# Kernel optimization log

Hardware: AMD Instinct MI355X
Metric: run time of the kernel (lower is better)

## Reference

```python
import math
import jax
import jax.numpy as jnp
from jax import lax
import numpy as np

D_MODEL = 2048
BATCH = 4
SEQ = 2048
DEPTH = 4
DEC_BATCH = 128
DEC_SEQ = 1

D_MIX = 2 * D_MODEL
BRANCH = D_MIX // 4
CONV_W = 4
EPS = 1e-6
TINY = 1e-30

HG_HEADS = 8
HG_DK = 128
HG_DV = BRANCH // HG_HEADS
HG_FDIM = HG_HEADS * HG_DK
HG_CHUNK = 16

RG_BLOCKS = 8
RG_BW = BRANCH // RG_BLOCKS
RG_C = 8.0

GLA_HEADS = 4
GLA_KDIM = BRANCH // 2
GLA_DK = GLA_KDIM // GLA_HEADS
GLA_DV = BRANCH // GLA_HEADS
GLA_RANK = 16
GLA_TAU = 16.0
GLA_CHUNK = 16

SSD_HEADDIM = 64
SSD_HEADS = BRANCH // SSD_HEADDIM
SSD_GROUPS = 2
SSD_DSTATE = 128
SSD_CONV_DIM = BRANCH + 2 * SSD_GROUPS * SSD_DSTATE
SSD_CHUNK = 64

IN_SIZES = (HG_FDIM, HG_FDIM, BRANCH, BRANCH,
            BRANCH, BRANCH,
            GLA_KDIM, GLA_KDIM, BRANCH, BRANCH, GLA_RANK,
            BRANCH, SSD_CONV_DIM, SSD_HEADS)
N_IN = sum(IN_SIZES)
IN_SPLIT_POINTS = tuple(int(v) for v in np.cumsum(IN_SIZES)[:-1])


def rmsnorm(x, w):
    xf = x.astype(jnp.float32)
    y = xf * lax.rsqrt(jnp.mean(xf * xf, axis=-1, keepdims=True) + EPS)
    return (y * w.astype(jnp.float32)).astype(x.dtype)


def group_rmsnorm(x, w, groups):
    shp = x.shape
    xg = x.astype(jnp.float32).reshape(shp[:-1] + (groups, shp[-1] // groups))
    xg = xg * lax.rsqrt(jnp.mean(xg * xg, axis=-1, keepdims=True) + EPS)
    return xg.reshape(shp) * w.astype(jnp.float32)


def pad_time(a, t_pad):
    extra = t_pad - a.shape[1]
    if extra == 0:
        return a
    widths = [(0, 0)] * a.ndim
    widths[1] = (0, extra)
    return jnp.pad(a, widths)


def causal_conv(x, buf, w, b):
    seq = x.shape[1]
    xc = jnp.concatenate([buf.astype(x.dtype), x], axis=1)
    y = xc[:, 0:seq] * w[0]
    for j in range(1, CONV_W):
        y = y + xc[:, j:j + seq] * w[j]
    return y + b, xc[:, seq:]


def chunked_gated_linear_attention(q, k, v, log_f, s0, chunk):
    bsz, seq, nh, dk = q.shape
    dv = v.shape[-1]
    c = min(chunk, seq)
    n = -(-seq // c)
    t_pad = n * c
    q, k, v, log_f = (pad_time(a, t_pad) for a in (q, k, v, log_f))
    rs = lambda a: a.reshape(bsz, n, c, nh, a.shape[-1])
    q, k, v, log_f = rs(q), rs(k), rs(v), rs(log_f)
    b = jnp.cumsum(log_f, axis=2)
    b_last = b[:, :, -1:]
    b_ref = b[:, :, c // 2:c // 2 + 1]
    q_rel = q * jnp.exp(b - b_ref)
    k_rel = k * jnp.exp(b_ref - b)
    q_in = q * jnp.exp(b)
    k_end = k * jnp.exp(b_last - b)
    causal = jnp.tril(jnp.ones((c, c), dtype=bool))
    scores = jnp.einsum('bnthk,bnshk->bnhts', q_rel, k_rel)
    scores = jnp.where(causal, scores, 0.0)
    o_intra = jnp.einsum('bnhts,bnshv->bnthv', scores, v)
    decay = jnp.exp(b_last[:, :, 0])

    def step(s, inp):
        qc, kc, vc, dc = inp
        o = jnp.einsum('bthk,bhkv->bthv', qc, s)
        s = dc[..., None] * s + jnp.einsum('bshk,bshv->bhkv', kc, vc)
        return s, o

    xs = tuple(jnp.moveaxis(a, 1, 0) for a in (q_in, k_end, v, decay))
    s_fin, o_inter = lax.scan(step, s0.astype(jnp.float32), xs)
    o = o_intra + jnp.moveaxis(o_inter, 0, 1)
    return o.reshape(bsz, t_pad, nh, dv)[:, :seq], s_fin


def ssd_chunked(x, dt, a_head, b_in, c_in, d_skip, s0, chunk):
    bsz, seq, nh, hp = x.shape
    ng, ds = b_in.shape[2], b_in.shape[3]
    r = nh // ng
    c = min(chunk, seq)
    n = -(-seq // c)
    t_pad = n * c
    x, dt, b_in, c_in = (pad_time(a, t_pad) for a in (x, dt, b_in, c_in))
    xr = x.reshape(bsz, n, c, ng, r, hp)
    dtr = dt.reshape(bsz, n, c, ng, r)
    br = b_in.reshape(bsz, n, c, ng, ds)
    cr = c_in.reshape(bsz, n, c, ng, ds)
    cum = jnp.cumsum(dtr * a_head.reshape(ng, r), axis=2)
    xdt = xr * dtr[..., None]
    causal = jnp.tril(jnp.ones((c, c), dtype=bool))[None, None, :, :, None, None]
    seg = cum[:, :, :, None] - cum[:, :, None, :]
    lmat = jnp.where(causal, jnp.exp(jnp.where(causal, seg, 0.0)), 0.0)
    cb = jnp.einsum('bctgd,bcsgd->bcgts', cr, br)
    y_intra = jnp.einsum('bcgts,bctsgr,bcsgrp->bctgrp', cb, lmat, xdt)
    dec_in = jnp.exp(cum)
    w_end = jnp.exp(cum[:, :, -1:] - cum)
    dec_chunk = jnp.exp(cum[:, :, -1])

    def step(s, inp):
        cc, di, bc, wc, xc, dc = inp
        y = jnp.einsum('btgd,btgr,bgrpd->btgrp', cc, di, s)
        s = dc[..., None, None] * s + jnp.einsum('bsgd,bsgr,bsgrp->bgrpd', bc, wc, xc)
        return s, y

    s_init = s0.astype(jnp.float32).reshape(bsz, ng, r, hp, ds)
    xs = tuple(jnp.moveaxis(a, 1, 0) for a in (cr, dec_in, br, w_end, xdt, dec_chunk))
    s_fin, y_inter = lax.scan(step, s_init, xs)
    y = y_intra + jnp.moveaxis(y_inter, 0, 1) + xr * d_skip.reshape(ng, r)[..., None]
    return y.reshape(bsz, t_pad, nh, hp)[:, :seq], s_fin.reshape(bsz, nh, hp, ds)


def _linear_combine(e1, e2):
    a1, b1 = e1
    a2, b2 = e2
    return a1 * a2, a2 * b1 + b2


def rg_lru(x, h0, w_r, b_r, w_i, b_i, lam):
    bsz, seq, width = x.shape
    xb = x.reshape(bsz, seq, RG_BLOCKS, RG_BW)
    r = jax.nn.sigmoid(jnp.einsum('btni,nij->btnj', xb, w_r) + b_r).reshape(bsz, seq, width)
    i = jax.nn.sigmoid(jnp.einsum('btni,nij->btnj', xb, w_i) + b_i).reshape(bsz, seq, width)
    log_a = -RG_C * r * jax.nn.softplus(-lam.astype(jnp.float32))
    a = jnp.exp(log_a)
    u = jnp.sqrt(jnp.maximum(-jnp.expm1(2.0 * log_a), 0.0)) * (i * x)
    u = u.at[:, 0].add(a[:, 0] * h0.astype(jnp.float32))
    _, h = lax.associative_scan(_linear_combine, (a, u), axis=1)
    return h, h[:, -1]


def hybrid_layer(x, s_hg, s_rg, s_rgc, s_gla, s_ssd, s_ssdc, lb,
                 rms_w, w_in, hg_norm, rg_conv_w, rg_conv_b, rg_w_r, rg_b_r,
                 rg_w_i, rg_b_i, rg_lambda, gla_w_up, gla_b_up, gla_norm,
                 ssd_conv_w, ssd_conv_b, ssd_dt_bias, ssd_a_log, ssd_d, ssd_norm, w_out):
    bsz, seq, _ = x.shape
    silu = jax.nn.silu
    heads = lambda a, nh: a.reshape(bsz, seq, nh, a.shape[-1] // nh)
    h = rmsnorm(x, rms_w)
    proj = jnp.einsum('btd,de->bte', h, w_in).astype(jnp.float32)
    (hg_q, hg_f, hg_i, hg_g, rg_x, rg_g, gl_q, gl_k, gl_v, gl_g, gl_a,
     ss_z, ss_xbc, ss_dt) = jnp.split(proj, IN_SPLIT_POINTS, axis=-1)

    lb = lb.astype(jnp.float32)
    f_gate = lb + (1.0 - lb) * jax.nn.sigmoid(hg_f)
    log_f = jnp.log(jnp.maximum(f_gate, TINY))
    k_hg = (1.0 - lb) * jax.nn.sigmoid(-hg_f)
    o_hg, s_hg_new = chunked_gated_linear_attention(
        heads(silu(hg_q), HG_HEADS), heads(k_hg, HG_HEADS), heads(hg_i, HG_HEADS),
        heads(log_f, HG_HEADS), s_hg, HG_CHUNK)
    y_hg = group_rmsnorm(o_hg.reshape(bsz, seq, BRANCH), hg_norm, HG_HEADS) * silu(hg_g)

    rg_xc, s_rgc_new = causal_conv(rg_x, s_rgc, rg_conv_w, rg_conv_b)
    h_rg, s_rg_new = rg_lru(rg_xc, s_rg, rg_w_r, rg_b_r, rg_w_i, rg_b_i, rg_lambda)
    y_rg = h_rg * silu(rg_g)

    log_a = jax.nn.log_sigmoid(jnp.einsum('btr,rk->btk', gl_a, gla_w_up) + gla_b_up) / GLA_TAU
    o_gl, s_gla_new = chunked_gated_linear_attention(
        heads(gl_q * GLA_DK ** -0.5, GLA_HEADS), heads(gl_k, GLA_HEADS), heads(gl_v, GLA_HEADS),
        heads(log_a, GLA_HEADS), s_gla, GLA_CHUNK)
    y_gl = group_rmsnorm(o_gl.reshape(bsz, seq, BRANCH), gla_norm, GLA_HEADS) * silu(gl_g)

    xbc, s_ssdc_new = causal_conv(ss_xbc, s_ssdc, ssd_conv_w, ssd_conv_b)
    xbc = silu(xbc)
    ss_x, ss_b, ss_c = jnp.split(xbc, (BRANCH, BRANCH + SSD_GROUPS * SSD_DSTATE), axis=-1)
    dt = jax.nn.softplus(ss_dt + ssd_dt_bias)
    a_head = -jnp.exp(ssd_a_log.astype(jnp.float32))
    y_ss, s_ssd_new = ssd_chunked(heads(ss_x, SSD_HEADS), dt, a_head, heads(ss_b, SSD_GROUPS),
                                  heads(ss_c, SSD_GROUPS), ssd_d, s_ssd, SSD_CHUNK)
    y_ss = group_rmsnorm(y_ss.reshape(bsz, seq, BRANCH) * silu(ss_z), ssd_norm, SSD_GROUPS)

    mix = jnp.concatenate([y_hg, y_rg, y_gl, y_ss], axis=-1).astype(w_out.dtype)
    x = x + jnp.einsum('bte,ed->btd', mix, w_out).astype(x.dtype)
    return x, (s_hg_new, s_rg_new, s_rgc_new, s_gla_new, s_ssd_new, s_ssdc_new)


def run_trunk(x, st_hg, st_rg, st_rgc, st_gla, st_ssd, st_ssdc, lb_all, layer_weights, rms_final):
    new = ([], [], [], [], [], [])
    for l in range(DEPTH):
        x, states = hybrid_layer(x, st_hg[l], st_rg[l], st_rgc[l], st_gla[l], st_ssd[l], st_ssdc[l],
                                 lb_all[l], *(w[l] for w in layer_weights))
        for lst, s in zip(new, states):
            lst.append(s)
    y = rmsnorm(x, rms_final)
    return y, tuple(jnp.stack(lst) for lst in new)


def setup_inputs(seed: int = 0) -> dict:
    key = jax.random.key(seed)
    ks = list(jax.random.split(key, 40))
    f32 = jnp.float32
    nrm = lambda shape, scale: scale * jax.random.normal(ks.pop(), shape, f32)
    x_prompt = nrm((BATCH, SEQ, D_MODEL), 1.0)
    x_sample = nrm((DEC_BATCH, DEC_SEQ, D_MODEL), 1.0)
# ... rest of the reference not shown
```

## Files before the change

kernel.hip:

```cpp
#include <hip/hip_runtime.h>
#include <cstdio>
#include <cstdint>

#ifndef MK_ONE_LAUNCH
#define MK_ONE_LAUNCH 1
#endif

#ifndef PROBE_LONG_REP
#define PROBE_LONG_REP 1
#endif
#ifndef PROBE_RG_REP
#define PROBE_RG_REP PROBE_LONG_REP
#endif
#ifndef PROBE_G1_NOEPI
#define PROBE_G1_NOEPI 0
#endif
#ifndef PROBE_G2
#define PROBE_G2 0
#endif
#ifndef PROBE_G1
#define PROBE_G1 1
#endif
#define LAS __attribute__((address_space(3)))
#define DI __device__ __forceinline__
// ... 431 lines not shown
        const int l = it >> 8, kb = (it >> 3) & 31, nb = it & 7, k = kb * 64 + c.lane;
        const float* wr = c.in[I_WIN] + ((size_t)l * D_MODEL + k) * N_IN + SRC_GLA; const float* up = c.in[I_GWU] + (size_t)l * 16 * 512 + nb * 64;
        const f32x4 a0 = *(const f32x4*)wr, a1 = *(const f32x4*)(wr + 4), a2 = *(const f32x4*)(wr + 8), a3 = *(const f32x4*)(wr + 12);
        const float rk = c.in[I_RMS][(size_t)l * D_MODEL + k];
        bf16_t* dst = c.win + ((size_t)l * LDP + C_GLF + nb * 64) * D_MODEL + k;
#pragma unroll 4
        for (int n = 0; n < 64; ++n) {
            const float s = a0.x * up[n] + a0.y * up[512 + n] + a0.z * up[1024 + n] + a0.w * up[1536 + n] + a1.x * up[2048 + n] + a1.y * up[2560 + n] + a1.z * up[3072 + n] + a1.w * up[3584 + n]
                          + a2.x * up[4096 + n] + a2.y * up[4608 + n] + a2.z * up[5120 + n] + a2.w * up[5632 + n] + a3.x * up[6144 + n] + a3.y * up[6656 + n] + a3.z * up[7168 + n] + a3.w * up[7680 + n];
            dst[(size_t)n * D_MODEL] = (bf16_t)f2bf(s * rk); }
    }
    for (int i = gt; i < DEPTH * 16 * D_MODEL; i += NGT) {
        const int l = i / (16 * D_MODEL), e = i % (16 * D_MODEL), n = e / D_MODEL, k = e % D_MODEL;
        c.win[((size_t)l * LDP + C_DT + n) * D_MODEL + k] = (bf16_t)f2bf(c.in[I_WIN][((size_t)l * D_MODEL + k) * N_IN + SRC_DT + n] * c.in[I_RMS][(size_t)l * D_MODEL + k]);
    }
    constexpr int PADW = (LDP - C_DT - 16) * D_MODEL * 2 / 16;
    for (int i = gt; i < DEPTH * PADW; i += NGT) { const int l = i / PADW, r = i % PADW;
        ((u32x4*)(c.win + ((size_t)l * LDP + C_DT + 16) * D_MODEL))[r] = (u32x4){0u, 0u, 0u, 0u}; }
    constexpr int PADX = (M_PAD - TT) * D_MODEL * 2 / 16;
    for (int i = gt; i < PADX; i += NGT) ((u32x4*)(c.xb + (size_t)TT * D_MODEL))[i] = (u32x4){0u, 0u, 0u, 0u};
    for (int r = gw; r < TT; r += NGW) {
        const f32x4* x4 = (const f32x4*)(r < TP ? c.in[I_XP] + (size_t)r * D_MODEL : c.in[I_XS] + (size_t)(r - TP) * D_MODEL);
        u32x2* o = (u32x2*)(c.xb + (size_t)r * D_MODEL); float s = 0.f;
#pragma unroll
        for (int j = 0; j < 8; ++j) { const f32x4 v = x4[c.lane + 64 * j]; s += (v.x * v.x + v.y * v.y) + (v.z * v.z + v.w * v.w); u32x2 p; p.x = pk2(v.x, v.y); p.y = pk2(v.z, v.w); o[c.lane + 64 * j] = p; }
        s = wave_sum(s, c.lane);
        if (c.lane == 0) c.rowsq[r] = s;
    }
    for (int i = gt; i < 1024; i += NGT) {
        const float* p = c.in[I_LB];
        const float a0 = p[i], a1 = p[1024 + i], a2 = p[2048 + i], a3 = p[3072 + i];
        const float mx = fmaxf(fmaxf(a0, a1), fmaxf(a2, a3));
        const float e0 = expf(a0 - mx), e1 = expf(a1 - mx), e2 = expf(a2 - mx), e3 = expf(a3 - mx);
        const float inv = 1.0f / (e0 + e1 + e2 + e3);
        c.lb[i] = 0.f; c.lb[1024 + i] = e1 * inv; c.lb[2048 + i] = (e1 + e2) * inv; c.lb[3072 + i] = (e1 + e2 + e3) * inv;
    }
}

DI void phase_final_norm(int wv) {
    const Ctx c = make_ctx(wv);
    const int gw = c.wg * 8 + c.wave, NGW = c.G * 8;
    const f32x4* w4 = (const f32x4*)c.in[I_RMSF];
    for (int r = gw; r < TT; r += NGW) {
        const u32x2* x2 = (const u32x2*)(c.xb + (size_t)r * D_MODEL);
        const float rstd = row_rstd(c.rowsq + DEPTH * M_PAD, r);
        f32x4* o = (f32x4*)(c.out + O_YP + (size_t)r * D_MODEL);
#pragma unroll
        for (int j = 0; j < 8; ++j) { const u32x2 p = x2[c.lane + 64 * j]; const f32x4 w = w4[c.lane + 64 * j];
            o[c.lane + 64 * j] = (f32x4){bflo(p.x) * rstd * w.x, bfhi(p.x) * rstd * w.y, bflo(p.y) * rstd * w.z, bfhi(p.y) * rstd * w.w}; }
    }
}

DI float ps4(const float* p) { return (p[0] + p[PST]) + (p[2 * PST] + p[3 * PST]); }
DI float conv1(const float* prow, float rs, int col, int ch, int nch, const float* cw, const float* cb, const float* buf) {
    return cb[ch] + cw[ch] * buf[ch] + cw[nch + ch] * buf[nch + ch] + cw[2 * nch + ch] * buf[2 * nch + ch] + cw[3 * nch + ch] * (ps4(prow + col + ch) * rs);
}
constexpr int SM_Q = 0, SM_K = 1024, SM_F = 2048, SM_V = 3072, SM_O = 4096, SM_WS = 5120, SM_PART = 5376;
DI void sample_item(const Ctx& c, int l, int s, int type) {
    LAS float* sm = (LAS float*)c.lds;
    LAS float* QS = sm + SM_Q; LAS float* KS = sm + SM_K; LAS float* FS = sm + SM_F; LAS float* VS = sm + SM_V; LAS float* OS_ = sm + SM_O; LAS float* WSUM = sm + SM_WS;
    const int tid = get_tid(c.wave), lane = tid & 63, w = c.wave;
    const float* pr = c.projs + (size_t)s * LDP; const float rs = row_rstd(c.rowsq + (size_t)l * M_PAD, TP + s);
    __syncthreads();
    if (type == 0) {
#pragma unroll
        for (int e = 0; e < 2; ++e) { const int ch = 2 * tid + e; const float qraw = (ps4(pr + C_HGQ + ch) * rs), fraw = (ps4(pr + C_HGF + ch) * rs), lbv = c.lb[(size_t)l * 1024 + ch];
            QS[ch] = silu(qraw); FS[ch] = fmaxf(lbv + (1.0f - lbv) * sigm(fraw), TINY); KS[ch] = (1.0f - lbv) * sigm(-fraw); VS[ch] = (ps4(pr + C_HGI + ch) * rs); }
    } else if (type == 1) {
#pragma unroll
        for (int e = 0; e < 2; ++e) { const int ch = 2 * tid + e; VS[ch] = (ps4(pr + C_GLV + ch) * rs);
            if (tid < 256) { QS[ch] = (ps4(pr + C_GLQ + ch) * rs) * 0.08838834764831845f; KS[ch] = (ps4(pr + C_GLK + ch) * rs);
                const float z = (ps4(pr + C_GLF + ch) * rs) + c.in[I_GBU][(size_t)l * 512 + ch]; FS[ch] = fexp(-softplus(-z) * (1.0f / 16.0f)); } }
    } else {
        const float* scw = c.in[I_SCW] + (size_t)l * 4 * 1536; const float* scb = c.in[I_SCB] + (size_t)l * 1536;
        const float* sbuf = c.in[I_SSSDC] + ((size_t)l * DEC + s) * 3 * 1536;
#pragma unroll
        for (int e = 0; e < 2; ++e) { const int ch = 2 * tid + e; VS[ch] = silu(conv1(pr, rs, C_XBC, ch, 1536, scw, scb, sbuf)); }
        if (tid < 256) { KS[tid] = silu(conv1(pr, rs, C_XBC, 1024 + tid, 1536, scw, scb, sbuf)); QS[tid] = silu(conv1(pr, rs, C_XBC, 1280 + tid, 1536, scw, scb, sbuf)); }
        if (tid < 16) { const float dt = softplus((ps4(pr + C_DT + tid) * rs) + c.in[I_DTB][l * 16 + tid]); FS[tid] = dt; FS[16 + tid] = fexp(-dt * expf(c.in[I_ALOG][l * 16 + tid])); }
    }
    __syncthreads();
    if (type < 2) {
        const int h = type == 0 ? w : (w >> 1), RS = type == 0 ? 128 : 256, voff = type == 0 ? 0 : 128 * (w & 1);
        const size_t sb = type == 0 ? (((size_t)l * DEC + s) * 8 + h) * 16384 : (((size_t)l * DEC + s) * 4 + h) * 32768;
        const float* s0 = (type == 0 ? c.in[I_SHG] : c.in[I_SGLA]) + sb; float* so = c.out + (type == 0 ? O_HG_S : O_GLA_S) + sb;
        const int vq = lane & 31, kh = lane >> 5, vb = (type == 0 ? h * 128 : h * 256 + voff) + 4 * vq, qb = h * 128;
        const f32x4 vv = *(const LAS f32x4*)(VS + vb); f32x4 o4 = (f32x4){0.f, 0.f, 0.f, 0.f};
        const int eo = kh * RS + voff + 4 * vq;
        f32x4 st[3][8];
#define SI_LOAD(bf, kb) do { _Pragma("unroll") for (int u = 0; u < 8; ++u) st[bf][u] = *(const f32x4*)(s0 + (size_t)(2 * (8 * (kb) + u)) * RS + eo); } while (0)
        SI_LOAD(0, 0); SI_LOAD(1, 1);
#pragma unroll
        for (int kb = 0; kb < 8; ++kb) {
            if (kb + 2 < 8) SI_LOAD((kb + 2) % 3, kb + 2);
#pragma unroll
            for (int u = 0; u < 8; ++u) { const int k = 2 * (8 * kb + u) + kh; const float fk = FS[qb + k], kk = KS[qb + k], qk = QS[qb + k];
                f32x4 t = st[kb % 3][u] * fk + vv * kk; o4 += t * qk; *(f32x4*)(so + (size_t)(2 * (8 * kb + u)) * RS + eo) = t; }
        }
#undef SI_LOAD
        o4.x += shx(o4.x, 32, lane); o4.y += shx(o4.y, 32, lane); o4.z += shx(o4.z, 32, lane); o4.w += shx(o4.w, 32, lane);
        if (kh == 0) *(LAS f32x4*)(OS_ + vb) = o4;
    } else {
        LAS float* PART = sm + SM_PART + w * 2304;
        const int nq = lane & 31, ph = lane >> 5, g = w >> 2;
        const f32x4 B4 = *(const LAS f32x4*)(KS + g * 128 + 4 * nq), C4 = *(const LAS f32x4*)(QS + g * 128 + 4 * nq);
        const float* s0 = c.in[I_SSSD] + (((size_t)l * DEC + s) * 16 + 2 * w) * 8192; float* so = c.out + O_SSD_S + (((size_t)l * DEC + s) * 16 + 2 * w) * 8192;
        const int eo = ph * 128 + 4 * nq;
        f32x4 st[3][8];
#define SI_LOAD(bf, kb) do { _Pragma("unroll") for (int u = 0; u < 8; ++u) st[bf][u] = *(const f32x4*)(s0 + (size_t)((kb) >> 2) * 8192 + (size_t)(2 * (8 * ((kb) & 3) + u)) * 128 + eo); } while (0)
        SI_LOAD(0, 0); SI_LOAD(1, 1);
#pragma unroll
        for (int kb = 0; kb < 8; ++kb) { const int h = 2 * w + (kb >> 2);
            if (kb + 2 < 8) SI_LOAD((kb + 2) % 3, kb + 2);
            const float dt = FS[h], dA = FS[16 + h];
#pragma unroll
            for (int u = 0; u < 8; ++u) { const int p = 2 * (8 * (kb & 3) + u) + ph; const float xv = VS[h * 64 + p] * dt;
                const f32x4 t = st[kb % 3][u] * dA + B4 * xv; *(f32x4*)(so + (size_t)(kb >> 2) * 8192 + (size_t)(2 * (8 * (kb & 3) + u)) * 128 + eo) = t;
                PART[p * 36 + nq] = (t.x * C4.x + t.y * C4.y) + (t.z * C4.z + t.w * C4.w); }
            if ((kb & 3) == 3) {
                asm volatile("s_waitcnt lgkmcnt(0)" ::: "memory");
                float o = 0.f;
#pragma unroll
                for (int q = 0; q < 8; ++q) { const f32x4 tt = *(const LAS f32x4*)(PART + lane * 36 + 4 * q); o += (tt.x + tt.y) + (tt.z + tt.w); }
                const float x = VS[h * 64 + lane], z = (ps4(pr + C_SSZ + h * 64 + lane) * rs);
                OS_[h * 64 + lane] = (o + c.in[I_SD][l * 16 + h] * x) * silu(z);
                asm volatile("s_waitcnt lgkmcnt(0)" ::: "memory"); }
        }
#undef SI_LOAD
    }
    __syncthreads();
    { const f32x2 o2 = *(const LAS f32x2*)(OS_ + 2 * tid);
// ... 301 lines not shown
    unsigned ux[11]; bf16_t gtr[16];
#define RG_LOAD(tn) do { const bf16_t* pq_ = P + (size_t)(row0 + (tn) + 8 * w) * LDP + C_RGX + n * 128 + 2 * lane; const bool first_ = ((tn) == 0 && w == 0); \
        _Pragma("unroll") for (int jx = 0; jx < 11; ++jx) ux[jx] = (first_ && jx < 3) ? 0u : *(const unsigned*)(pq_ + (ptrdiff_t)(jx - 3) * LDP); \
        const bf16_t* pg_ = P + (size_t)(row0 + (tn) + 32 * tb) * LDP; const int goff_ = 4 * hh * LDP + C_RGG + ch; \
        _Pragma("unroll") for (int i = 0; i < 16; ++i) gtr[i] = (pg_ + (size_t)((i & 3) + 8 * (i >> 2)) * LDP)[goff_]; } while (0)
    RG_LOAD(0);
    for (int ck = -(SEQ / 64) * (PROBE_RG_REP - 1); ck < SEQ / 64; ++ck) {
        if (PROBE_RG_REP > 1 && ck == 0) hcarry = 0.f;
        const int t0 = (ck & (SEQ / 64 - 1)) * 64;
#pragma unroll
        for (int i = 0; i < 8; ++i) { const int t = 8 * w + i;
            const float x0 = cb[0] + cw[0][0] * bflo(ux[i]) + cw[1][0] * bflo(ux[i + 1]) + cw[2][0] * bflo(ux[i + 2]) + cw[3][0] * bflo(ux[i + 3]);
            const float x1 = cb[1] + cw[0][1] * bfhi(ux[i]) + cw[1][1] * bfhi(ux[i + 1]) + cw[2][1] * bfhi(ux[i + 2]) + cw[3][1] * bfhi(ux[i + 3]);
            *(LAS f32x2*)(XCF + t * 128 + 2 * lane) = (f32x2){x0, x1}; *(LAS unsigned*)(L + R_XCB + t * SQ + 4 * lane) = pk2(x0, x1); }
        float gt[16];
#pragma unroll
        for (int i = 0; i < 16; ++i) gt[i] = bf1(gtr[i]);
        lds_barrier();
        if (ck + 1 < SEQ / 64) RG_LOAD(((ck + 1) & (SEQ / 64 - 1)) * 64);
        f32x16 R, I; ZERO16(R); ZERO16(I);
#pragma unroll
        for (int ks = 0; ks < 8; ++ks) { const bf16x8 a = ldfrag(L + R_XCB + (32 * tb + r) * SQ + (16 * ks + 8 * hh) * 2); R = mfma32(a, Br[ks], R); I = mfma32(a, Bi[ks], I); }
        float av[16], uv[16];
#pragma unroll
        for (int i = 0; i < 16; ++i) { const int t = 32 * tb + crow(i, hh); const float xc = XCF[t * 128 + j];
            const float e1 = fexp(fminf(-(R[i] + brv), 40.f)), e2 = fexp(fminf(-(I[i] + biv), 40.f)), p1 = 1.0f + e1, p2 = 1.0f + e2, inv = rcp(p1 * p2);
            const float rr = p2 * inv, ii = p1 * inv;
            const float la = -8.0f * rr * sp, a = fexp(la), x2 = 2.0f * la;
            const float ser = -x2 * (1.0f + 0.5f * x2 * (1.0f + 0.33333334f * x2 * (1.0f + 0.25f * x2 * (1.0f + 0.2f * x2))));
            const float om = fabsf(x2) < 0.25f ? ser : 1.0f - a * a;
            av[i] = a; uv[i] = __builtin_amdgcn_sqrtf(fmaxf(om, 0.f)) * (ii * xc); }
#pragma unroll
        for (int g = 0; g < 4; ++g) { float A = 1.f, U = 0.f;
#pragma unroll
            for (int m = 0; m < 4; ++m) { U = av[4 * g + m] * U + uv[4 * g + m]; A *= av[4 * g + m]; }
            const int gi = 8 * tb + 2 * g + hh; SUMA[gi * 128 + j] = A; SUMU[gi * 128 + j] = U; }
        lds_barrier();
        if (tid < 128) { float hc = hcarry, sa[16], su[16];
#pragma unroll
            for (int gi = 0; gi < 16; ++gi) { sa[gi] = SUMA[gi * 128 + tid]; su[gi] = SUMU[gi * 128 + tid]; }
#pragma unroll
            for (int gi = 0; gi < 16; ++gi) { HIN[gi * 128 + tid] = hc; hc = sa[gi] * hc + su[gi]; }
            hcarry = hc; }
        lds_barrier();
        { bf16_t* pm = c.mix + (size_t)(row0 + t0 + 32 * tb) * D_MIX; const int moff = 4 * hh * D_MIX + 1024 + ch;
#pragma unroll
          for (int g = 0; g < 4; ++g) { float hc = HIN[(8 * tb + 2 * g + hh) * 128 + j];
#pragma unroll
            for (int m = 0; m < 4; ++m) { const int i = 4 * g + m; hc = av[i] * hc + uv[i];
                (pm + (size_t)((i & 3) + 8 * (i >> 2)) * D_MIX)[moff] = (bf16_t)f2bf(hc * gt[i]); } } }
    }
#undef RG_LOAD
    if (tid < 128) c.out[O_RG_P + ((size_t)l * NB + b) * 1024 + n * 128 + tid] = hcarry;
}

DI void rg_sample_unit(const Ctx& c, int l, int n) {
    LAS unsigned char* L = c.lds;
    const int tid = get_tid(c.wave), lane = tid & 63, w = c.wave, r = lane & 31, hh = lane >> 5;
    const int tb = w >> 2, jb = w & 3;
    const int j = 32 * jb + r, ch = n * 128 + j;
    LAS float* XCF = (LAS float*)(L + R_XCF);
    bf16x8 Br[8], Bi[8];
    rg_load_gates(c, l, n, tid, j, hh, Br, Bi);
    const float sp = softplus(-c.in[I_LAM][l * 1024 + ch]), brv = c.in[I_BR][(l * 8 + n) * 128 + j], biv = c.in[I_BI][(l * 8 + n) * 128 + j];
    float cw[4][2], cb[2];
#pragma unroll
    for (int e = 0; e < 2; ++e) {
#pragma unroll
        for (int m = 0; m < 4; ++m) cw[m][e] = c.in[I_RCW][l * 4 * 1024 + m * 1024 + n * 128 + 2 * lane + e];
        cb[e] = c.in[I_RCB][l * 1024 + n * 128 + 2 * lane + e]; }
    for (int chunk = 0; chunk < 2; ++chunk) {
        __syncthreads();
#pragma unroll
        for (int i = 0; i < 8; ++i) { const int t = 8 * w + i, s = 64 * chunk + t;
            const float* buf = c.in[I_SRGC] + ((size_t)l * DEC + s) * 3 * 1024 + n * 128 + 2 * lane;
            const f32x2 b0 = *(const f32x2*)buf, b1 = *(const f32x2*)(buf + 1024), b2 = *(const f32x2*)(buf + 2048), xn = (f32x2){ps4(c.projs + (size_t)s * LDP + C_RGX + n * 128 + 2 * lane), ps4(c.projs + (size_t)s * LDP + C_RGX + n * 128 + 2 * lane + 1)} * row_rstd(c.rowsq + (size_t)l * M_PAD, TP + s);
            const float x0 = cb[0] + cw[0][0] * b0.x + cw[1][0] * b1.x + cw[2][0] * b2.x + cw[3][0] * xn.x;
            const float x1 = cb[1] + cw[0][1] * b0.y + cw[1][1] * b1.y + cw[2][1] * b2.y + cw[3][1] * xn.y;
            *(LAS f32x2*)(XCF + t * 128 + 2 * lane) = (f32x2){x0, x1}; *(LAS unsigned*)(L + R_XCB + t * SQ + 4 * lane) = pk2(x0, x1); }
        __syncthreads();
        f32x16 R, I; ZERO16(R); ZERO16(I);
#pragma unroll
        for (int ks = 0; ks < 8; ++ks) { const bf16x8 a = ldfrag(L + R_XCB + (32 * tb + r) * SQ + (16 * ks + 8 * hh) * 2); R = mfma32(a, Br[ks], R); I = mfma32(a, Bi[ks], I); }
#pragma unroll
        for (int i = 0; i < 16; ++i) { const int t = 32 * tb + crow(i, hh), s = 64 * chunk + t;
            const float rr = sigm(R[i] + brv), ii = sigm(I[i] + biv), xc = XCF[t * 128 + j];
            const float la = -8.0f * rr * sp, a = fexp(la);
            const float hn = a * c.in[I_SRG][((size_t)l * DEC + s) * 1024 + ch] + sqrtf(fmaxf(neg_expm1(2.0f * la), 0.f)) * (ii * xc);
            c.mix[(size_t)(TP + s) * D_MIX + 1024 + ch] = (bf16_t)f2bf(hn * silu(ps4(c.projs + (size_t)s * LDP + C_RGG + ch) * row_rstd(c.rowsq + (size_t)l * M_PAD, TP + s)));
            c.out[O_RG_S + ((size_t)l * DEC + s) * 1024 + ch] = hn; }
    }
}

#ifndef PROBE_REP_LONG
#define PROBE_REP_LONG 1
#endif
#ifndef PROBE_G1_REP
#define PROBE_G1_REP 1
#endif
#ifndef PROBE_REP_SHORT
#define PROBE_REP_SHORT 1
#endif
DI void xbc_prepass_item(const Ctx& c, int l, int it) {
    const int tid = get_tid(c.wave);
    const float* scw = c.in[I_SCW] + (size_t)l * 4 * 1536; const float* scb = c.in[I_SCB] + (size_t)l * 1536;
    const int r0 = ((it & 7) >> 1) * SEQ + (it >> 3) * 64 + (it & 1) * 32;
    const bool head = (r0 & (SEQ - 1)) == 0;
    for (int p = tid; p < 768; p += 512) {
        float cw[4][2], cb[2];
#pragma unroll
        for (int e = 0; e < 2; ++e) { cb[e] = scb[2 * p + e];
#pragma unroll
            for (int m = 0; m < 4; ++m) cw[m][e] = scw[m * 1536 + 2 * p + e]; }
        const bf16_t* src = c.proj + (size_t)r0 * LDP + C_XBC + 2 * p; bf16_t* dst = c.xbcs + (size_t)r0 * 1536 + 2 * p;
        unsigned u[35];
#pragma unroll
        for (int i = 0; i < 35; ++i) u[i] = (head && i < 3) ? 0u : *(const unsigned*)(src + (ptrdiff_t)(i - 3) * LDP);
#pragma unroll
        for (int i = 0; i < 32; ++i) {
            const float a = silu(cb[0] + cw[0][0] * bflo(u[i]) + cw[1][0] * bflo(u[i + 1]) + cw[2][0] * bflo(u[i + 2]) + cw[3][0] * bflo(u[i + 3]));
            const float b = silu(cb[1] + cw[0][1] * bfhi(u[i]) + cw[1][1] * bfhi(u[i + 1]) + cw[2][1] * bfhi(u[i + 2]) + cw[3][1] * bfhi(u[i + 3]));
            *(unsigned*)(dst + (size_t)i * 1536) = pk2(a, b); }
    }
}
DI void phase_mixer(int l, int wv) {
    const Ctx c = make_ctx(wv);
    constexpr int PER_B = 8 + 8 + 8 + 8;
    constexpr int N_LONG = NB * PER_B, N_SHORT = 8 + DEC * 3;
    constexpr int NREP = 1;
    volatile LAS int* slot = (volatile LAS int*)(c.lds + MISC_OFF + 64);
    unsigned* xpre = c.ctl + CW_XPRE + 128 * l;
    if (c.wg >= N_LONG || c.G <= N_LONG) {
        const int nfree = c.G > N_LONG ? c.G - N_LONG : c.G, first = c.G > N_LONG ? c.wg - N_LONG : c.wg;
        for (int it = first; it < TP / 32; it += nfree) {
            xbc_prepass_item(c, l, it);
            asm volatile("s_waitcnt vmcnt(0)" ::: "memory"); __syncthreads();
            if (c.tid == 0) { __builtin_amdgcn_fence(__ATOMIC_RELEASE, "agent"); asm volatile("s_waitcnt vmcnt(0)" ::: "memory");
                __hip_atomic_fetch_add(xpre + (it < 128 ? 0 : 64), 1u, __ATOMIC_RELAXED, __HIP_MEMORY_SCOPE_AGENT); }
        }
    }
    for (int rep = 0; rep < NREP; ++rep) {
    unsigned* ctr = c.ctl + CW_QCTR + 64 * (l * 4 + rep);
    int cur = c.wg; bool dyn = false;
    for (;;) {
        int item;
        if (!dyn) { if (cur < N_LONG) { item = cur; cur += c.G; } else { dyn = true; continue; } }
        else {
            __syncthreads();
            if (c.tid == 0) *slot = (int)atomicAdd(ctr, 1u);
            __syncthreads();
            item = N_LONG + *slot;
            if (item >= N_LONG + N_SHORT) break;
        }
        if (item < N_LONG) {
            const int b = item & 3, u = item >> 2;
            if (u < 8) la_head_unit<1>(c, l, b, u); else if (u < 16) la_head_unit<0>(c, l, b, u - 8); else if (u < 24) {
                if (c.tid == 0) { unsigned sp = 0; while (__hip_atomic_load(xpre, __ATOMIC_RELAXED, __HIP_MEMORY_SCOPE_AGENT) < 128u) { __builtin_amdgcn_s_sleep(8); if (++sp > (1u << 22)) break; }
                    __builtin_amdgcn_fence(__ATOMIC_ACQUIRE, "agent"); asm volatile("s_waitcnt vmcnt(0)" ::: "memory"); }
                __syncthreads();
                la_head_unit<2>(c, l, b, u - 16); } else rg_chunk_unit(c, l, b, u - 24);
            __syncthreads();
        } else { const int it = item - N_LONG;
            for (int rp = 0; rp < PROBE_REP_SHORT; ++rp) { if (it < 8) rg_sample_unit(c, l, it); else sample_item(c, l, (it - 8) / 3, (it - 8) % 3); } }
    }
    __syncthreads();
    }
}

DI void conv_states(const Ctx& c, int l) {
    const int gt = c.wg * 512 + get_tid(c.wave), NGT = c.G * 512;
    for (int i = gt; i < NB * 3 * 2560; i += NGT) {
        const int q = i / 7680, e = i % 7680, j = e / 2560, ch = e % 2560; const bool isrg = ch < 1024; const int chh = isrg ? ch : ch - 1024;
        const float v = bf1(c.proj[(size_t)(q * SEQ + SEQ - 3 + j) * LDP + (isrg ? C_RGX : C_XBC) + chh]);
        c.out[isrg ? O_RGC_P + ((size_t)l * NB + q) * 3072 + j * 1024 + chh : O_SSDC_P + ((size_t)l * NB + q) * 4608 + j * 1536 + chh] = v;
    }
    for (int i = gt; i < DEC * 1280; i += NGT) {
        const int s = i / 1280, e = i % 1280;
        if (e < 512) ((f32x4*)(c.out + O_RGC_S + ((size_t)l * DEC + s) * 3072))[e] = ((const f32x4*)(c.in[I_SRGC] + ((size_t)l * DEC + s) * 3072 + 1024))[e];
        else ((f32x4*)(c.out + O_SSDC_S + ((size_t)l * DEC + s) * 4608))[e - 512] = ((const f32x4*)(c.in[I_SSSDC] + ((size_t)l * DEC + s) * 4608 + 1536))[e - 512];
    }
    for (int i = gt; i < DEC * 2560; i += NGT) {
        const int s = i / 2560, ch = i % 2560; const bool isrg = ch < 1024; const int chh = isrg ? ch : ch - 1024;
        const float v = ps4(c.projs + (size_t)s * LDP + (isrg ? C_RGX : C_XBC) + chh) * row_rstd(c.rowsq + (size_t)l * M_PAD, TP + s);
        c.out[isrg ? O_RGC_S + ((size_t)l * DEC + s) * 3072 + 2048 + chh : O_SSDC_S + ((size_t)l * DEC + s) * 4608 + 3072 + chh] = v;
    }
}

DI void phase_dt(const Ctx& c, int l) {
    LAS float* PT = (LAS float*)c.lds;
    const int tid = get_tid(c.wave), lane = tid & 63, w = c.wave, r = lane & 31, hh = lane >> 5;
    for (int rt = c.wg; rt < TP / 32; rt += c.G) {
        const bf16_t* pa = c.xb + (size_t)(rt * 32 + r) * D_MODEL + w * 256 + 8 * hh;
        const bf16_t* pb = c.win + ((size_t)l * LDP + C_DT + r) * D_MODEL + w * 256 + 8 * hh;
        f32x16 acc; ZERO16(acc);
#pragma unroll
        for (int k4 = 0; k4 < 16; k4 += 8) { bf16x8 fa[8], fb[8];
#pragma unroll
            for (int u = 0; u < 8; ++u) { fa[u] = *(const bf16x8*)(pa + 16 * (k4 + u)); fb[u] = *(const bf16x8*)(pb + 16 * (k4 + u)); }
#pragma unroll
            for (int u = 0; u < 8; ++u) acc = mfma32(fa[u], fb[u], acc); }
        __syncthreads();
#pragma unroll
        for (int i = 0; i < 16; ++i) PT[w * 1024 + crow(i, hh) * 32 + r] = acc[i];
        __syncthreads();
        { const int row = tid >> 4, col = tid & 15; float s = 0.f;
#pragma unroll
          for (int q = 0; q < 8; ++q) s += PT[q * 1024 + row * 32 + col];
          c.dtb[(size_t)(rt * 32 + row) * 16 + col] = softplus(s * row_rstd(c.rowsq + (size_t)l * M_PAD, rt * 32 + row) + c.in[I_DTB][l * 16 + col]); }
    }
}

DI void g2_sample(const Ctx& c, int l) {
    LAS float* PT = (LAS float*)c.lds;
    const int tid = get_tid(c.wave), lane = tid & 63, w = c.wave, rr = lane & 15, quad = lane >> 4;
    float* rsq_next = c.rowsq + (size_t)(l + 1) * M_PAD;
    for (int ct = c.wg; ct < D_MODEL / 8; ct += c.G) {
        const bf16_t* pa = c.mix + (size_t)(TP + rr) * D_MIX + 512 * w + 8 * quad;
        const bf16_t* pb = c.wout + (size_t)l * D_MODEL * D_MIX + (size_t)(8 * ct + (rr & 7)) * D_MIX + 512 * w + 8 * quad;
        f32x4 acc[8];
#pragma unroll
        for (int rt = 0; rt < 8; ++rt) acc[rt] = (f32x4){0.f, 0.f, 0.f, 0.f};
#pragma unroll 1
        for (int k2 = 0; k2 < 16; k2 += 2) { bf16x8 fa[2][8], fb[2];
#pragma unroll
            for (int u = 0; u < 2; ++u) { fb[u] = *(const bf16x8*)(pb + 32 * (k2 + u));
#pragma unroll
                for (int rt = 0; rt < 8; ++rt) fa[u][rt] = *(const bf16x8*)(pa + (size_t)16 * rt * D_MIX + 32 * (k2 + u)); }
#pragma unroll
            for (int u = 0; u < 2; ++u) { const bf16x8 z = {0, 0, 0, 0, 0, 0, 0, 0}; const bf16x8 bb = rr < 8 ? fb[u] : z;
#pragma unroll
                for (int rt = 0; rt < 8; ++rt) acc[rt] = __builtin_amdgcn_mfma_f32_16x16x32_bf16(fa[u][rt], bb, acc[rt], 0, 0, 0); } }
        __syncthreads();
#pragma unroll
        for (int rt = 0; rt < 8; ++rt)
#pragma unroll
            for (int j = 0; j < 4; ++j) PT[(w * 128 + 16 * rt + 4 * quad + j) * 16 + rr] = acc[rt][j];
        __syncthreads();
        { const int row = tid >> 2, c2 = 2 * (tid & 3); float x0 = 0.f, x1 = 0.f;
#pragma unroll
          for (int q = 0; q < 8; ++q) { const f32x2 t = *(const LAS f32x2*)(PT + (q * 128 + row) * 16 + c2); x0 += t.x; x1 += t.y; }
          unsigned* xp = (unsigned*)(c.xb + (size_t)(TP + row) * D_MODEL + 8 * ct + c2); const unsigned o = *xp;
          x0 += bflo(o); x1 += bfhi(o); *xp = pk2(x0, x1);
          float ss = x0 * x0 + x1 * x1; ss += shx(ss, 1, lane); ss += shx(ss, 2, lane);
          if ((tid & 3) == 0) atomicAdd(rsq_next + TP + row, ss); }
    }
}

__global__ void __launch_bounds__(512, 2) mk_fwd(Params p) {
    extern __shared__ __attribute__((aligned(16))) unsigned char lds_raw[];
    LAS unsigned char* lds = (LAS unsigned char*)lds_raw;
    volatile LAS unsigned* misc = (volatile LAS unsigned*)(lds + MISC_OFF);
    const int wv = __builtin_amdgcn_readfirstlane(threadIdx.x >> 6);
    if (threadIdx.x < 32) misc[threadIdx.x] = 0u;
    __syncthreads();
    const int lo = p.ph_lo, hi = p.ph_hi;
    unsigned* barw = (unsigned*)(p.ws + WS_CTL) + CW_BAR;
    XcdBarrier bar; bar.bar = barw; bar.x = 0; bar.st = misc;
    if (hi - lo > 1) bar = xcd_barrier_post(barw, misc, get_tid(wv));
#define PH_IN(k) (lo <= (k) && (k) < hi)
#define SEAM(k) do { if (PH_IN(k) && PH_IN((k) + 1)) xcd_barrier(bar, wv); } while (0)
    if (PH_IN(0)) { phase_prologue(wv); }
    SEAM(0);
    for (int l = 0; l < DEPTH; ++l) {
        const int pb = 1 + 3 * l;
        if (PH_IN(pb)) {
            __syncthreads();
            const Ctx c = make_ctx(wv);
            {
                pg8::Gemm g{c.xb, c.win + (size_t)l * LDP * D_MODEL, TP, N_MAIN, D_MODEL, D_MODEL, D_MODEL}; pg8::StaticOrder S; S.init(TP, N_MAIN, c.G, c.wg); S.rep = PROBE_G1; S.balance = 1;
                pg8::EpiProj E{c.proj, c.lb + (size_t)l * 1024, c.in[I_HGN] + (size_t)l * 1024, c.in[I_GLN] + (size_t)l * 1024, c.in[I_GBU] + (size_t)l * 512, c.rowsq + (size_t)l * M_PAD};
                pg8::gemm_phase<pg8::EpiProj, pg8::StaticOrder>(c.lds, g, S, E, wv); }
            __syncthreads();
            {
                const int pn = c.wg % 49, ks = c.wg / 49;
                pg8::Gemm g{c.xb + (size_t)TP * D_MODEL + ks * 512, c.win + (size_t)l * LDP * D_MODEL + ks * 512, 256, LDP, 512, D_MODEL, D_MODEL};
                pg8::OneUnit S{0, pn, c.wg < 196 ? 1 : 0};
                pg8::EpiSample E{c.projs + (size_t)ks * PST};
                pg8::gemm_phase<pg8::EpiSample, pg8::OneUnit>(c.lds, g, S, E, wv); }
            __syncthreads();
            phase_dt(c, l);
            __syncthreads();
        }
        SEAM(pb);
        if (PH_IN(pb + 1)) phase_mixer(l, wv);
        SEAM(pb + 1);
        if (PH_IN(pb + 2)) {
            __syncthreads();
            const Ctx c = make_ctx(wv);
            {
                pg8::Gemm g{c.mix, c.wout + (size_t)l * D_MODEL * D_MIX, TP, D_MODEL, D_MIX, D_MIX, D_MIX}; pg8::StaticOrder S; S.init(TP, D_MODEL, c.G, c.wg);
                LAS float* tab = (LAS float*)(c.lds + pg8::STAGE_BYTES);
                pg8::EpiResid E{c.xb, c.rowsq + (size_t)(l + 1) * M_PAD, tab};
                const float* stats = (const float*)(c.ctl + CW_STATS) + (size_t)l * TP * 6;
                for (int i = 0; ; ++i) { pg8::Unit u; if (!S.next(i, u)) break;
                    __syncthreads();
                    { const int tid = get_tid(wv);
                      if (tid < 256) { const float* st = stats + (size_t)(u.pm * 256 + tid) * 6;
                        const f32x2 sa = *(const f32x2*)st, sb = *(const f32x2*)(st + 2), sc = *(const f32x2*)(st + 4);
                        const float d0 = __builtin_amdgcn_rsqf(sa.x * (1.0f / 512.0f) + EPS), d1 = __builtin_amdgcn_rsqf(sa.y * (1.0f / 512.0f) + EPS);
                        const float g0 = __builtin_amdgcn_rsqf(sb.x * (1.0f / 256.0f) + EPS), g1 = __builtin_amdgcn_rsqf(sb.y * (1.0f / 256.0f) + EPS), g2 = __builtin_amdgcn_rsqf(sc.x * (1.0f / 256.0f) + EPS), g3 = __builtin_amdgcn_rsqf(sc.y * (1.0f / 256.0f) + EPS);
                        tab[tid] = rcp(g0); tab[256 + tid] = g0 * rcp(g1); tab[512 + tid] = g1 * rcp(g2); tab[768 + tid] = g2 * rcp(g3); tab[1024 + tid] = g3 * rcp(d0); tab[1280 + tid] = d0 * rcp(d1); tab[1536 + tid] = d1; } }
                    __syncthreads();
                    pg8::OneUnit O{u.pm, u.pn, 1};
                    pg8::gemm_phase<pg8::EpiResid, pg8::OneUnit>(c.lds, g, O, E, wv); }
            }
            __syncthreads();
            g2_sample(c, l);
            __syncthreads();
            conv_states(c, l);
        }
        SEAM(pb + 2);
    }
    if (PH_IN(NPHASE - 1)) phase_final_norm(wv);
#undef PH_IN
#undef SEAM
}

extern "C" void kernel_launch(void* const* d_in, const int* in_sizes, int n_in, void* d_out, int out_size, void* d_ws, size_t ws_size, hipStream_t stream) {
    static int grid = 0;
    if (grid == 0) {
        if (n_in != N_INPUTS || (size_t)out_size != O_END || ws_size < WS_END) { fprintf(stderr, "kernel_launch: unexpected shapes (n_in %d out %d ws %zu)\n", n_in, out_size, ws_size); grid = -1; return; }
        int dev = 0, cus = 0;
        if (hipGetDevice(&dev) != hipSuccess || hipDeviceGetAttribute(&cus, hipDeviceAttributeMultiprocessorCount, dev) != hipSuccess) { grid = -1; return; }
        if (hipFuncSetAttribute((const void*)mk_fwd, hipFuncAttributeMaxDynamicSharedMemorySize, LDS_BYTES) != hipSuccess) { fprintf(stderr, "kernel_launch: hipFuncSetAttribute failed\n"); grid = -1; return; }
        int per_cu = 0;
        if (hipOccupancyMaxActiveBlocksPerMultiprocessor(&per_cu, (const void*)mk_fwd, 512, LDS_BYTES) != hipSuccess || per_cu < 1) fprintf(stderr, "kernel_launch: occupancy query says %d\n", per_cu);
        (void)hipGetLastError();
        grid = cus;
    }
    if (grid < 0) return;
    (void)hipMemsetAsync((char*)d_ws + WS_CTL, 0, CTL_ZERO_BYTES, stream);
    Params p{};
    for (int i = 0; i < N_INPUTS; ++i) p.in[i] = (const float*)d_in[i];
    p.out = (float*)d_out; p.ws = (unsigned char*)d_ws;
#if MK_ONE_LAUNCH
    p.ph_lo = 0; p.ph_hi = NPHASE;
    hipLaunchKernelGGL(mk_fwd, dim3(grid), dim3(512), LDS_BYTES, stream, p);
#else
    for (int ph = 0; ph < NPHASE; ++ph) { p.ph_lo = ph; p.ph_hi = ph + 1; hipLaunchKernelGGL(mk_fwd, dim3(grid), dim3(512), LDS_BYTES, stream, p); }
#endif
}
```

Measured before the change: 3.196 ms.

## Fuse conv-state writes into mixer units and retile sample out-projection GEMM

Removes the separate conv_states pass. New rolling conv buffers are now written by the units that already load them: the SSD sample conv, the RG sample conv loop, the RG prompt scan tail and the SSD prompt conv tail. This cuts a grid-wide sweep and its barrier per layer. The g2_sample out-projection is also retiled from 8-column strips with 8 row tiles to 32x32 tiles with register double-buffered loads, giving more work items and better reuse. The change adds code complexity and slightly more register pressure in the conv loops.

```diff
diff --git a/kernel.hip b/kernel.hip
--- a/kernel.hip
+++ b/kernel.hip
@@ -507,8 +507,10 @@
 }
 
 DI float ps4(const float* p) { return (p[0] + p[PST]) + (p[2 * PST] + p[3 * PST]); }
-DI float conv1(const float* prow, float rs, int col, int ch, int nch, const float* cw, const float* cb, const float* buf) {
-    return cb[ch] + cw[ch] * buf[ch] + cw[nch + ch] * buf[nch + ch] + cw[2 * nch + ch] * buf[2 * nch + ch] + cw[3 * nch + ch] * (ps4(prow + col + ch) * rs);
+DI float conv1(const float* prow, float rs, int col, int ch, int nch, const float* cw, const float* cb, const float* buf, float* nbuf) {
+    const float b0 = buf[ch], b1 = buf[nch + ch], b2 = buf[2 * nch + ch], xn = ps4(prow + col + ch) * rs, w0 = cw[ch], w1 = cw[nch + ch], w2 = cw[2 * nch + ch], w3 = cw[3 * nch + ch], bb = cb[ch];
+    nbuf[ch] = b1; nbuf[nch + ch] = b2; nbuf[2 * nch + ch] = xn;
+    return bb + w0 * b0 + w1 * b1 + w2 * b2 + w3 * xn;
 }
 constexpr int SM_Q = 0, SM_K = 1024, SM_F = 2048, SM_V = 3072, SM_O = 4096, SM_WS = 5120, SM_PART = 5376;
 DI void sample_item(const Ctx& c, int l, int s, int type) {
@@ -528,10 +530,12 @@
                 const float z = (ps4(pr + C_GLF + ch) * rs) + c.in[I_GBU][(size_t)l * 512 + ch]; FS[ch] = fexp(-softplus(-z) * (1.0f / 16.0f)); } }
     } else {
         const float* scw = c.in[I_SCW] + (size_t)l * 4 * 1536; const float* scb = c.in[I_SCB] + (size_t)l * 1536;
-        const float* sbuf = c.in[I_SSSDC] + ((size_t)l * DEC + s) * 3 * 1536;
-#pragma unroll
-        for (int e = 0; e < 2; ++e) { const int ch = 2 * tid + e; VS[ch] = silu(conv1(pr, rs, C_XBC, ch, 1536, scw, scb, sbuf)); }
-        if (tid < 256) { KS[tid] = silu(conv1(pr, rs, C_XBC, 1024 + tid, 1536, scw, scb, sbuf)); QS[tid] = silu(conv1(pr, rs, C_XBC, 1280 + tid, 1536, scw, scb, sbuf)); }
+        const float* sbuf = c.in[I_SSSDC] + ((size_t)l * DEC + s) * 3 * 1536; float* nbuf = c.out + O_SSDC_S + ((size_t)l * DEC + s) * 4608;
+        float cv0, cv1, cv2 = 0.f, cv3 = 0.f;
+        cv0 = conv1(pr, rs, C_XBC, 2 * tid, 1536, scw, scb, sbuf, nbuf); cv1 = conv1(pr, rs, C_XBC, 2 * tid + 1, 1536, scw, scb, sbuf, nbuf);
+        if (tid < 256) { cv2 = conv1(pr, rs, C_XBC, 1024 + tid, 1536, scw, scb, sbuf, nbuf); cv3 = conv1(pr, rs, C_XBC, 1280 + tid, 1536, scw, scb, sbuf, nbuf); }
+        VS[2 * tid] = silu(cv0); VS[2 * tid + 1] = silu(cv1);
+        if (tid < 256) { KS[tid] = silu(cv2); QS[tid] = silu(cv3); }
         if (tid < 16) { const float dt = softplus((ps4(pr + C_DT + tid) * rs) + c.in[I_DTB][l * 16 + tid]); FS[tid] = dt; FS[16 + tid] = fexp(-dt * expf(c.in[I_ALOG][l * 16 + tid])); }
     }
     __syncthreads();
@@ -939,6 +943,9 @@
     }
 #undef RG_LOAD
     if (tid < 128) c.out[O_RG_P + ((size_t)l * NB + b) * 1024 + n * 128 + tid] = hcarry;
+    if (w == 7) {
+#pragma unroll
+        for (int jx = 0; jx < 3; ++jx) *(f32x2*)(c.out + O_RGC_P + ((size_t)l * NB + b) * 3072 + jx * 1024 + n * 128 + 2 * lane) = (f32x2){bflo(ux[8 + jx]), bfhi(ux[8 + jx])}; }
 }
 
 DI void rg_sample_unit(const Ctx& c, int l, int n) {
@@ -958,13 +965,20 @@
         cb[e] = c.in[I_RCB][l * 1024 + n * 128 + 2 * lane + e]; }
     for (int chunk = 0; chunk < 2; ++chunk) {
         __syncthreads();
+        f32x2 cb0[8], cb1[8], cb2[8], cxn[8];
+#pragma unroll
+        for (int i = 0; i < 8; ++i) { const int s = 64 * chunk + 8 * w + i;
+            const float* buf = c.in[I_SRGC] + ((size_t)l * DEC + s) * 3 * 1024 + n * 128 + 2 * lane;
+            cb0[i] = *(const f32x2*)buf; cb1[i] = *(const f32x2*)(buf + 1024); cb2[i] = *(const f32x2*)(buf + 2048);
+            cxn[i] = (f32x2){ps4(c.projs + (size_t)s * LDP + C_RGX + n * 128 + 2 * lane), ps4(c.projs + (size_t)s * LDP + C_RGX + n * 128 + 2 * lane + 1)} * row_rstd(c.rowsq + (size_t)l * M_PAD, TP + s); }
 #pragma unroll
         for (int i = 0; i < 8; ++i) { const int t = 8 * w + i, s = 64 * chunk + t;
-            const float* buf = c.in[I_SRGC] + ((size_t)l * DEC + s) * 3 * 1024 + n * 128 + 2 * lane;
-            const f32x2 b0 = *(const f32x2*)buf, b1 = *(const f32x2*)(buf + 1024), b2 = *(const f32x2*)(buf + 2048), xn = (f32x2){ps4(c.projs + (size_t)s * LDP + C_RGX + n * 128 + 2 * lane), ps4(c.projs + (size_t)s * LDP + C_RGX + n * 128 + 2 * lane + 1)} * row_rstd(c.rowsq + (size_t)l * M_PAD, TP + s);
+            const f32x2 b0 = cb0[i], b1 = cb1[i], b2 = cb2[i], xn = cxn[i];
             const float x0 = cb[0] + cw[0][0] * b0.x + cw[1][0] * b1.x + cw[2][0] * b2.x + cw[3][0] * xn.x;
             const float x1 = cb[1] + cw[0][1] * b0.y + cw[1][1] * b1.y + cw[2][1] * b2.y + cw[3][1] * xn.y;
-            *(LAS f32x2*)(XCF + t * 128 + 2 * lane) = (f32x2){x0, x1}; *(LAS unsigned*)(L + R_XCB + t * SQ + 4 * lane) = pk2(x0, x1); }
+            *(LAS f32x2*)(XCF + t * 128 + 2 * lane) = (f32x2){x0, x1}; *(LAS unsigned*)(L + R_XCB + t * SQ + 4 * lane) = pk2(x0, x1);
+            float* nb = c.out + O_RGC_S + ((size_t)l * DEC + s) * 3072 + n * 128 + 2 * lane;
+            *(f32x2*)nb = b1; *(f32x2*)(nb + 1024) = b2; *(f32x2*)(nb + 2048) = xn; }
         __syncthreads();
         f32x16 R, I; ZERO16(R); ZERO16(I);
 #pragma unroll
@@ -1008,6 +1022,9 @@
             const float a = silu(cb[0] + cw[0][0] * bflo(u[i]) + cw[1][0] * bflo(u[i + 1]) + cw[2][0] * bflo(u[i + 2]) + cw[3][0] * bflo(u[i + 3]));
             const float b = silu(cb[1] + cw[0][1] * bfhi(u[i]) + cw[1][1] * bfhi(u[i + 1]) + cw[2][1] * bfhi(u[i + 2]) + cw[3][1] * bfhi(u[i + 3]));
             *(unsigned*)(dst + (size_t)i * 1536) = pk2(a, b); }
+        if (((r0 + 32) & (SEQ - 1)) == 0) {
+#pragma unroll
+            for (int jx = 0; jx < 3; ++jx) *(f32x2*)(c.out + O_SSDC_P + ((size_t)l * NB + r0 / SEQ) * 4608 + jx * 1536 + 2 * p) = (f32x2){bflo(u[32 + jx]), bfhi(u[32 + jx])}; }
     }
 }
 DI void phase_mixer(int l, int wv) {
@@ -1054,25 +1071,6 @@
     }
 }
 
-DI void conv_states(const Ctx& c, int l) {
-    const int gt = c.wg * 512 + get_tid(c.wave), NGT = c.G * 512;
-    for (int i = gt; i < NB * 3 * 2560; i += NGT) {
-        const int q = i / 7680, e = i % 7680, j = e / 2560, ch = e % 2560; const bool isrg = ch < 1024; const int chh = isrg ? ch : ch - 1024;
-        const float v = bf1(c.proj[(size_t)(q * SEQ + SEQ - 3 + j) * LDP + (isrg ? C_RGX : C_XBC) + chh]);
-        c.out[isrg ? O_RGC_P + ((size_t)l * NB + q) * 3072 + j * 1024 + chh : O_SSDC_P + ((size_t)l * NB + q) * 4608 + j * 1536 + chh] = v;
-    }
-    for (int i = gt; i < DEC * 1280; i += NGT) {
-        const int s = i / 1280, e = i % 1280;
-        if (e < 512) ((f32x4*)(c.out + O_RGC_S + ((size_t)l * DEC + s) * 3072))[e] = ((const f32x4*)(c.in[I_SRGC] + ((size_t)l * DEC + s) * 3072 + 1024))[e];
-        else ((f32x4*)(c.out + O_SSDC_S + ((size_t)l * DEC + s) * 4608))[e - 512] = ((const f32x4*)(c.in[I_SSSDC] + ((size_t)l * DEC + s) * 4608 + 1536))[e - 512];
-    }
-    for (int i = gt; i < DEC * 2560; i += NGT) {
-        const int s = i / 2560, ch = i % 2560; const bool isrg = ch < 1024; const int chh = isrg ? ch : ch - 1024;
-        const float v = ps4(c.projs + (size_t)s * LDP + (isrg ? C_RGX : C_XBC) + chh) * row_rstd(c.rowsq + (size_t)l * M_PAD, TP + s);
-        c.out[isrg ? O_RGC_S + ((size_t)l * DEC + s) * 3072 + 2048 + chh : O_SSDC_S + ((size_t)l * DEC + s) * 4608 + 3072 + chh] = v;
-    }
-}
-
 DI void phase_dt(const Ctx& c, int l) {
     LAS float* PT = (LAS float*)c.lds;
     const int tid = get_tid(c.wave), lane = tid & 63, w = c.wave, r = lane & 31, hh = lane >> 5;
@@ -1101,35 +1099,43 @@
     LAS float* PT = (LAS float*)c.lds;
     const int tid = get_tid(c.wave), lane = tid & 63, w = c.wave, rr = lane & 15, quad = lane >> 4;
     float* rsq_next = c.rowsq + (size_t)(l + 1) * M_PAD;
-    for (int ct = c.wg; ct < D_MODEL / 8; ct += c.G) {
-        const bf16_t* pa = c.mix + (size_t)(TP + rr) * D_MIX + 512 * w + 8 * quad;
-        const bf16_t* pb = c.wout + (size_t)l * D_MODEL * D_MIX + (size_t)(8 * ct + (rr & 7)) * D_MIX + 512 * w + 8 * quad;
-        f32x4 acc[8];
-#pragma unroll
-        for (int rt = 0; rt < 8; ++rt) acc[rt] = (f32x4){0.f, 0.f, 0.f, 0.f};
-#pragma unroll 1
-        for (int k2 = 0; k2 < 16; k2 += 2) { bf16x8 fa[2][8], fb[2];
-#pragma unroll
-            for (int u = 0; u < 2; ++u) { fb[u] = *(const bf16x8*)(pb + 32 * (k2 + u));
-#pragma unroll
-                for (int rt = 0; rt < 8; ++rt) fa[u][rt] = *(const bf16x8*)(pa + (size_t)16 * rt * D_MIX + 32 * (k2 + u)); }
-#pragma unroll
-            for (int u = 0; u < 2; ++u) { const bf16x8 z = {0, 0, 0, 0, 0, 0, 0, 0}; const bf16x8 bb = rr < 8 ? fb[u] : z;
-#pragma unroll
-                for (int rt = 0; rt < 8; ++rt) acc[rt] = __builtin_amdgcn_mfma_f32_16x16x32_bf16(fa[u][rt], bb, acc[rt], 0, 0, 0); } }
+    for (int it = c.wg; it < 4 * (D_MODEL / 32); it += c.G) {
+        const int rb = it & 3, ct = it >> 2;
+        const bf16_t* pa = c.mix + (size_t)(TP + 32 * rb + rr) * D_MIX + 512 * w + 8 * quad;
+        const bf16_t* pb = c.wout + (size_t)l * D_MODEL * D_MIX + (size_t)(32 * ct + rr) * D_MIX + 512 * w + 8 * quad;
+        f32x4 acc[2][2];
+#pragma unroll
+        for (int rt = 0; rt < 2; ++rt) { acc[rt][0] = (f32x4){0.f, 0.f, 0.f, 0.f}; acc[rt][1] = acc[rt][0]; }
+        bf16x8 fa0[4][2], fb0[4][2], fa1[4][2], fb1[4][2];
+#define G2S_LOAD(FA, FB, k4) do { _Pragma("unroll") for (int u = 0; u < 4; ++u) _Pragma("unroll") for (int t = 0; t < 2; ++t) { \
+            FA[u][t] = *(const bf16x8*)(pa + (size_t)16 * t * D_MIX + 32 * ((k4) + u)); FB[u][t] = *(const bf16x8*)(pb + (size_t)16 * t * D_MIX + 32 * ((k4) + u)); } } while (0)
+#define G2S_MMA(FA, FB) do { _Pragma("unroll") for (int u = 0; u < 4; ++u) _Pragma("unroll") for (int rt = 0; rt < 2; ++rt) _Pragma("unroll") for (int nt = 0; nt < 2; ++nt) \
+            acc[rt][nt] = __builtin_amdgcn_mfma_f32_16x16x32_bf16(FA[u][rt], FB[u][nt], acc[rt][nt], 0, 0, 0); } while (0)
+        G2S_LOAD(fa0, fb0, 0);
+        G2S_LOAD(fa1, fb1, 4);
+        G2S_MMA(fa0, fb0);
+        G2S_LOAD(fa0, fb0, 8);
+        G2S_MMA(fa1, fb1);
+        G2S_LOAD(fa1, fb1, 12);
+        G2S_MMA(fa0, fb0);
+        G2S_MMA(fa1, fb1);
+#undef G2S_LOAD
+#undef G2S_MMA
         __syncthreads();
 #pragma unroll
-        for (int rt = 0; rt < 8; ++rt)
-#pragma unroll
-            for (int j = 0; j < 4; ++j) PT[(w * 128 + 16 * rt + 4 * quad + j) * 16 + rr] = acc[rt][j];
+        for (int rt = 0; rt < 2; ++rt)
+#pragma unroll
+            for (int nt = 0; nt < 2; ++nt)
+#pragma unroll
+                for (int j = 0; j < 4; ++j) PT[(w * 32 + 16 * rt + 4 * quad + j) * 32 + 16 * nt + rr] = acc[rt][nt][j];
         __syncthreads();
-        { const int row = tid >> 2, c2 = 2 * (tid & 3); float x0 = 0.f, x1 = 0.f;
-#pragma unroll
-          for (int q = 0; q < 8; ++q) { const f32x2 t = *(const LAS f32x2*)(PT + (q * 128 + row) * 16 + c2); x0 += t.x; x1 += t.y; }
-          unsigned* xp = (unsigned*)(c.xb + (size_t)(TP + row) * D_MODEL + 8 * ct + c2); const unsigned o = *xp;
+        { const int row = tid >> 4, c2 = 2 * (tid & 15); float x0 = 0.f, x1 = 0.f;
+#pragma unroll
+          for (int q = 0; q < 8; ++q) { const f32x2 t = *(const LAS f32x2*)(PT + (q * 32 + row) * 32 + c2); x0 += t.x; x1 += t.y; }
+          unsigned* xp = (unsigned*)(c.xb + (size_t)(TP + 32 * rb + row) * D_MODEL + 32 * ct + c2); const unsigned o = *xp;
           x0 += bflo(o); x1 += bfhi(o); *xp = pk2(x0, x1);
-          float ss = x0 * x0 + x1 * x1; ss += shx(ss, 1, lane); ss += shx(ss, 2, lane);
-          if ((tid & 3) == 0) atomicAdd(rsq_next + TP + row, ss); }
+          float ss = x0 * x0 + x1 * x1; ss += shx(ss, 1, lane); ss += shx(ss, 2, lane); ss += shx(ss, 4, lane); ss += shx(ss, 8, lane);
+          if ((tid & 15) == 0) atomicAdd(rsq_next + TP + 32 * rb + row, ss); }
     }
 }
 
@@ -1193,8 +1199,6 @@
             }
             __syncthreads();
             g2_sample(c, l);
-            __syncthreads();
-            conv_states(c, l);
         }
         SEAM(pb + 2);
     }
```

Measured after the change: 3.098 ms. -3.1%, faster.
